# Kernel tuning notes

Hardware: AMD Instinct MI355X
Metric: run time of the kernel (lower is better)

The kernel has to match this reference:

```python
"""Hybrid bidirectional encoder trunk: 4 interleaved layers (multi-scale pooling mixer / 2-D neighbourhood attention), each followed by a squared-ReLU MLP, pre-RMSNorm, plain residuals, final RMSNorm.
The same parameter arrays are applied to two request groups.
Inputs:  x_prompt (BATCH, SEQ, D_MODEL), x_sample (DEC_BATCH, DEC_SEQ, D_MODEL), weights.
Outputs: (y_prompt (BATCH, SEQ, D_MODEL), y_sample (DEC_BATCH, DEC_SEQ, D_MODEL)).
"""
import jax, jax.numpy as jnp
from jax import lax
import numpy as np

D_MODEL = 1024
BATCH = 32
SEQ = 2048
DEPTH = 4
DEC_BATCH = 16
DEC_SEQ = 4096

GRID_W = 64
N_MIXERS = 2
POOL_WINDOWS = (2, 4, 8, 16)
N_POOL_GROUPS = 4
POOL_GROUP = D_MODEL // N_POOL_GROUPS
N_HEADS = 16
HEAD_DIM = D_MODEL // N_HEADS
WIN_ROWS = 8
WIN_COLS = 16
Q_BLOCK_COLS = 16
K_BLOCK_COLS = Q_BLOCK_COLS + WIN_COLS
N_COL_BLOCKS = GRID_W // Q_BLOCK_COLS
D_FF = 4 * D_MODEL
RMS_EPS = 1e-6
NEG_INF = -1e30
N_POOL_LAYERS = (DEPTH + 1) // 2
N_ATTN_LAYERS = DEPTH // 2


def rms_norm(x, g):
    xf = x.astype(jnp.float32)
    y = xf * lax.rsqrt(jnp.mean(xf * xf, axis=-1, keepdims=True) + RMS_EPS)
    return (y * g.astype(jnp.float32)).astype(x.dtype)


def pool_mixer(h, w_groups, scale):
    b, s, _ = h.shape
    hg = h.reshape(b, s, N_POOL_GROUPS, POOL_GROUP).astype(jnp.float32)
    cs = jnp.concatenate([jnp.zeros((b, 1, N_POOL_GROUPS, POOL_GROUP), jnp.float32),
                          jnp.cumsum(hg, axis=1)], axis=1)
    t = jnp.arange(s)[:, None]
    w = jnp.array(POOL_WINDOWS, dtype=jnp.int32)[None, :]
    lo = jnp.clip(t - w // 2, 0, s - 1)
    hi = jnp.clip(t + w // 2 - 1, 0, s - 1)
    g_idx = jnp.arange(N_POOL_GROUPS)[None, :]
    window_sum = cs[:, hi + 1, g_idx, :] - cs[:, lo, g_idx, :]
    count = (hi - lo + 1).astype(jnp.float32)[None, :, :, None]
    pooled = (window_sum / count - hg).astype(h.dtype)
    mixed = jnp.einsum('bsgc,gcd->bsgd', pooled, w_groups)
    return mixed.reshape(b, s, D_MODEL) * scale


def _column_structure():
    qc = np.arange(GRID_W).reshape(N_COL_BLOCKS, Q_BLOCK_COLS)
    kb_start = np.clip(np.arange(N_COL_BLOCKS) * Q_BLOCK_COLS - WIN_COLS // 2, 0, GRID_W - K_BLOCK_COLS)
    kc = kb_start[:, None] + np.arange(K_BLOCK_COLS)[None, :]
    win_start = np.clip(qc - WIN_COLS // 2, 0, GRID_W - WIN_COLS)
    col_valid = (kc[:, None, :] >= win_start[:, :, None]) & (kc[:, None, :] < win_start[:, :, None] + WIN_COLS)
    dc_idx = np.clip(kc[:, None, :] - qc[:, :, None] + WIN_COLS - 1, 0, 2 * WIN_COLS - 2)
    return kc, col_valid, dc_idx


def neighborhood_attention(h, w_qkv, w_o, rpb):
    b, s, _ = h.shape
    rows = s // GRID_W
    kr = min(WIN_ROWS, rows)
    qkv = h @ w_qkv
    q, k, v = jnp.split(qkv, 3, axis=-1)
    q = q.reshape(b, rows, GRID_W, N_HEADS, HEAD_DIM) * (HEAD_DIM ** -0.5)
    k = k.reshape(b, rows, GRID_W, N_HEADS, HEAD_DIM)
    v = v.reshape(b, rows, GRID_W, N_HEADS, HEAD_DIM)
    kc_np, col_valid_np, dc_idx_np = _column_structure()
    kc = jnp.asarray(kc_np)
    col_valid = jnp.asarray(col_valid_np)[:, :, None, :]
    dc_idx = jnp.asarray(dc_idx_np)[:, :, None, :]

    def row_block(args):
        r, q_row = args
        r0 = jnp.clip(r - kr // 2, 0, rows - kr)
        k_rows = lax.dynamic_slice_in_dim(k, r0, kr, axis=1)
        v_rows = lax.dynamic_slice_in_dim(v, r0, kr, axis=1)
        k_blk = k_rows[:, :, kc]
        v_blk = v_rows[:, :, kc]
        qb = q_row.reshape(b, N_COL_BLOCKS, Q_BLOCK_COLS, N_HEADS, HEAD_DIM)
        sc = jnp.einsum('bjqhd,brjchd->bhjqrc', qb, k_blk,
                        preferred_element_type=jnp.float32)
        dr_idx = (r0 + jnp.arange(kr) - r + WIN_ROWS - 1)[None, None, :, None]
        bias = rpb[:, dr_idx, dc_idx]
        sc = jnp.where(col_valid, sc + bias[None].astype(jnp.float32), NEG_INF)
        p = jax.nn.softmax(sc, axis=(-2, -1)).astype(v.dtype)
        o = jnp.einsum('bhjqrc,brjchd->bjqhd', p, v_blk)
        return o.reshape(b, GRID_W, D_MODEL)

    out = lax.map(row_block, (jnp.arange(rows), jnp.moveaxis(q, 1, 0)))
    out = jnp.moveaxis(out, 0, 1).reshape(b, s, D_MODEL)
    return out @ w_o


def trunk(x, norm_mix, pool_w, pool_scale, w_qkv, rpb, w_o, norm_mlp, w_up, w_down, norm_final):
    for i in range(DEPTH):
        h = rms_norm(x, norm_mix[i])
        j = i // N_MIXERS
        if i % N_MIXERS == 0:
            x = x + pool_mixer(h, pool_w[j], pool_scale[j])
        else:
            x = x + neighborhood_attention(h, w_qkv[j], w_o[j], rpb[j])
        h = rms_norm(x, norm_mlp[i])
        x = x + jnp.square(jax.nn.relu(h @ w_up[i])) @ w_down[i]
    return rms_norm(x, norm_final)


def setup_inputs(seed: int = 0) -> dict:
    key = jax.random.key(seed)
    ks = jax.random.split(key, 12)
    f32 = jnp.float32
    return {
        "x_prompt": jax.random.normal(ks[0], (BATCH, SEQ, D_MODEL), f32),
        "x_sample": jax.random.normal(ks[1], (DEC_BATCH, DEC_SEQ, D_MODEL), f32),
        "norm_mix": 1.0 + 0.02 * jax.random.normal(ks[2], (DEPTH, D_MODEL), f32),
        "pool_w": jax.random.normal(ks[3], (N_POOL_LAYERS, N_POOL_GROUPS, POOL_GROUP, POOL_GROUP), f32) * POOL_GROUP ** -0.5,
        "pool_scale": 1.0 + 0.02 * jax.random.normal(ks[4], (N_POOL_LAYERS, D_MODEL), f32),
        "w_qkv": jax.random.normal(ks[5], (N_ATTN_LAYERS, D_MODEL, 3 * D_MODEL), f32) * D_MODEL ** -0.5,
        "rpb": 0.1 * jax.random.normal(ks[6], (N_ATTN_LAYERS, N_HEADS, 2 * WIN_ROWS - 1, 2 * WIN_COLS - 1), f32),
        "w_o": jax.random.normal(ks[7], (N_ATTN_LAYERS, D_MODEL, D_MODEL), f32) * D_MODEL ** -0.5,
        "norm_mlp": 1.0 + 0.02 * jax.random.normal(ks[8], (DEPTH, D_MODEL), f32),
        "w_up": jax.random.normal(ks[9], (DEPTH, D_MODEL, D_FF), f32) * D_MODEL ** -0.5,
        "w_down": jax.random.normal(ks[10], (DEPTH, D_FF, D_MODEL), f32) * D_FF ** -0.5,
        "norm_final": 1.0 + 0.02 * jax.random.normal(ks[11], (D_MODEL,), f32),
    }


def reference(x_prompt, x_sample, norm_mix, pool_w, pool_scale, w_qkv, rpb, w_o, norm_mlp, w_up, w_down, norm_final):
    y_prompt = trunk(x_prompt, norm_mix, pool_w, pool_scale, w_qkv, rpb, w_o, norm_mlp, w_up, w_down, norm_final)
    y_sample = trunk(x_sample, norm_mix, pool_w, pool_scale, w_qkv, rpb, w_o, norm_mlp, w_up, w_down, norm_final)
    return (y_prompt, y_sample)
```

## Files before the change

kernel.hip:

```cpp
#include <hip/hip_runtime.h>
#include <hip/hip_cooperative_groups.h>
#include <cstdio>
#include <cstdint>
namespace cg = cooperative_groups;
namespace pg8 {
#define PG8_LAS __attribute__((address_space(3)))
typedef unsigned short bf16_t;
typedef short bf16x8 __attribute__((ext_vector_type(8)));
typedef float f32x4 __attribute__((ext_vector_type(4)));
typedef unsigned u32x4 __attribute__((ext_vector_type(4)));
constexpr int BM = 256, BK = 64, HALF = 128, HTB = HALF * BK * 2  , STAGE_BYTES = 8 * HTB, NXCD = 8, WGM = 8;

__host__ __device__ __forceinline__ int lds_byte(int r, int c) { const int st = (r >> 4) * 2 + (c >> 5), rr = r & 15, cc = c & 31, ob = rr * 64 + cc * 2; return st * 1024 + (ob ^ (((ob >> 9) & 1) << 5)); }
__host__ __device__ __forceinline__ void stage_rc(int b, int& R, int& C) { const int st = b / 1024, sb = b % 1024, swz = sb ^ (((sb >> 9) & 1) << 5); R = (st >> 1) * 16 + swz / 64; C = (st & 1) * 32 + (swz % 64) / 2; }
__host__ __device__ __forceinline__ int perm32(int rho) { const int n = rho >> 4, i = rho & 15; return 8 * (i >> 2) + 4 * n + (i & 3); }

struct Unit { int pm, pn; };
struct Gemm { const bf16_t* A; const bf16_t* Bt; int M, N, K; size_t a_pn_stride; };

struct StaticOrder {
    int nM, nN, nwg, G, c;
    __host__ __device__ void init(int M, int N, int G_, int c_) { nM = M / BM; nN = N / BM; nwg = nM * nN; G = G_; c = c_; }
    __host__ __device__ bool next(int i, Unit& u) const {
        const long L = (long)i * G + c; if (L >= nwg) return false;
        int wgid = (int)L; { const int q = nwg / NXCD, r = nwg % NXCD, xcd = wgid % NXCD, off = wgid / NXCD; wgid = (xcd < r ? xcd * (q + 1) : r * (q + 1) + (xcd - r) * q) + off; }
        const int nig = WGM * nN, gid = wgid / nig, fm = gid * WGM, gsz = (nM - fm) < WGM ? (nM - fm) : WGM;
        u.pm = fm + ((wgid % nig) % gsz); u.pn = (wgid % nig) / gsz; return true;
    }
    __device__ __forceinline__ void a_ready(const Unit&) const {}
    __device__ __forceinline__ void done(const Unit&) const {}
};

__device__ __forceinline__ unsigned cvt_pk_bf16(float lo, float hi) { unsigned r; asm volatile("v_cvt_pk_bf16_f32 %0, %1, %2" : "=v"(r) : "v"(lo), "v"(hi)); return r; }
typedef float f32x2 __attribute__((ext_vector_type(2)));
template <int ACT, bool RS> struct EpiBf16 {
    static constexpr bool PERM = true, AFTER_DRAIN = false;
    bf16_t* O; int ldc; int split_cols; size_t split_stride; float scale0; const float* st;
    __device__ __forceinline__ void operator()(const f32x4 (&acc)[2][2][4][2], const Unit& u, int wr, int wc, int fr, int fq) const {
        const int row0 = u.pm * BM + wr * 64 + fr; int colt = u.pn * BM; bf16_t* base = O;
        float sc = 1.f; if (split_cols) { const int t = colt / split_cols; base += (size_t)t * split_stride; colt -= t * split_cols; if (t == 0) sc = scale0; }
        const int col0 = colt + wc * 32 + 8 * fq;
#pragma unroll
        for (int ai = 0; ai < 2; ++ai)
#pragma unroll
            for (int m = 0; m < 4; ++m) { const int row = row0 + ai * HALF + m * 16; bf16_t* rowp = base + (size_t)row * ldc + col0;
                float f = sc;
                if (RS) { const f32x4 pv = *(const f32x4*)(st + (size_t)row * 16 + 4 * fq); float ss = (pv[0] + pv[1]) + (pv[2] + pv[3]); ss += __shfl_xor(ss, 16); ss += __shfl_xor(ss, 32);
                    const float r = __builtin_amdgcn_rsqf(ss * (1.0f / 1024.0f) + 1e-6f); f *= (ACT == 2) ? r * r : r; }
#pragma unroll
                for (int bj = 0; bj < 2; ++bj) { f32x4 v0 = acc[ai][bj][m][0], v1 = acc[ai][bj][m][1];
                    if (ACT == 2) {
#pragma unroll
                        for (int e = 0; e < 4; ++e) { const float a = fmaxf(v0[e], 0.f), b = fmaxf(v1[e], 0.f); v0[e] = a * a; v1[e] = b * b; } }
                    v0 = v0 * f; v1 = v1 * f; u32x4 w; w.x = cvt_pk_bf16(v0[0], v0[1]); w.y = cvt_pk_bf16(v0[2], v0[3]); w.z = cvt_pk_bf16(v1[0], v1[1]); w.w = cvt_pk_bf16(v1[2], v1[3]);
                    *(u32x4*)(rowp + bj * HALF) = w; } }
    }
};
struct EpiRes {
    static constexpr bool PERM = true, AFTER_DRAIN = false;
    const float* base; float* out; bf16_t* xn; float* st; int ldc;
    __device__ __forceinline__ void operator()(const f32x4 (&acc)[2][2][4][2], const Unit& u, int wr, int wc, int fr, int fq) const {
        const int col0 = u.pn * BM + wc * 32 + 8 * fq;
#pragma unroll
        for (int ai = 0; ai < 2; ++ai)
#pragma unroll
            for (int m = 0; m < 4; ++m) { const int row = u.pm * BM + ai * HALF + wr * 64 + m * 16 + fr; const size_t off = (size_t)row * ldc + col0; float ss = 0.f;
#pragma unroll
                for (int bj = 0; bj < 2; ++bj) {
                    const f32x4 o0 = *(const f32x4*)(base + off + bj * HALF) + acc[ai][bj][m][0], o1 = *(const f32x4*)(base + off + bj * HALF + 4) + acc[ai][bj][m][1];
                    *(f32x4*)(out + off + bj * HALF) = o0; *(f32x4*)(out + off + bj * HALF + 4) = o1;
                    if (xn) { u32x4 w; w.x = cvt_pk_bf16(o0[0], o0[1]); w.y = cvt_pk_bf16(o0[2], o0[3]); w.z = cvt_pk_bf16(o1[0], o1[1]); w.w = cvt_pk_bf16(o1[2], o1[3]);
                        *(u32x4*)(xn + off + bj * HALF) = w;
                        ss += (o0[0] * o0[0] + o0[1] * o0[1]) + (o0[2] * o0[2] + o0[3] * o0[3]) + (o1[0] * o1[0] + o1[1] * o1[1]) + (o1[2] * o1[2] + o1[3] * o1[3]); } }
                if (xn) { ss += __shfl_xor(ss, 16); ss += __shfl_xor(ss, 32); if (fq == 0) st[(size_t)row * 16 + u.pn * 4 + wc] = ss; } }
    }
};
template <class Epi, class Sched, bool ALIGN_EPI = false, bool SP2 = false>
__device__ __forceinline__ void gemm_phase(PG8_LAS unsigned char* lds, const Gemm g, const Sched& S, const Epi& E, const int tid_in) {
    const int tid = tid_in, wid = __builtin_amdgcn_readfirstlane(tid >> 6), lane = tid & 63, wr = wid >> 2, wc = wid & 3, fr = lane & 15, fq = lane >> 4;
    const int K = g.K, nt = K / BK;
    unsigned voffA[2], voffB[2];
#pragma unroll
    for (int i = 0; i < 2; ++i) { int R, C; stage_rc(tid * 16 + i * 8192, R, C); const int Rb = Epi::PERM ? ((R & ~31) + perm32(R & 31)) : R;
        voffA[i] = (unsigned)(R * K + C) * 2u; voffB[i] = (unsigned)(Rb * K + C) * 2u; }
    const size_t kstep = (size_t)(BK * 2);
    const size_t hstep = (size_t)HALF * K * 2;
    const size_t tstep = 2 * hstep;
    const unsigned ldsw = (unsigned)wid * 1024u;
    const int aoff = lds_byte(wr * 64 + fr, fq * 8), boff = lds_byte(wc * 32 + fr, fq * 8);
#define PG8_SA(b, h) (((b) * 2 + (h)) * HTB)
#define PG8_SB(b, h) ((4 + (b) * 2 + (h)) * HTB)
#define PG8_STAGE(bufoff, gbase, voff) do { _Pragma("unroll") for (int _i = 0; _i < 2; ++_i) \
        __builtin_amdgcn_global_load_lds((const unsigned*)((const char*)(gbase) + (voff)[_i]), (PG8_LAS unsigned*)(lds + (bufoff) + ldsw + _i * 8192), 16, 0, 0); } while (0)
#define PG8_LDA(dst, b, h) do { _Pragma("unroll") for (int m = 0; m < 4; ++m) _Pragma("unroll") for (int k = 0; k < 2; ++k) dst[m][k] = *(const PG8_LAS bf16x8*)(lds + PG8_SA(b, h) + aoff + m * 2048 + k * 1024); } while (0)
#define PG8_LDB(dst, b, h) do { _Pragma("unroll") for (int n = 0; n < 2; ++n) _Pragma("unroll") for (int k = 0; k < 2; ++k) dst[n][k] = *(const PG8_LAS bf16x8*)(lds + PG8_SB(b, h) + boff + n * 2048 + k * 1024); } while (0)
#define PG8_MMA(ai, bj, At, Bt) do { __builtin_amdgcn_s_setprio(1); _Pragma("unroll") for (int m = 0; m < 4; ++m) _Pragma("unroll") for (int n = 0; n < 2; ++n) _Pragma("unroll") for (int k = 0; k < 2; ++k) \
        acc[ai][bj][m][n] = __builtin_amdgcn_mfma_f32_16x16x32_bf16(Bt[n][k], At[m][k], acc[ai][bj][m][n], 0, 0, 0); __builtin_amdgcn_s_setprio(0); } while (0)
// ... 125 lines not shown
constexpr size_t WS_PG = WS_XN + (size_t)CH * D * 2;
constexpr size_t WS_ACT = WS_PG + (size_t)CH * D * 2;
constexpr size_t WS_CTL = 0, CTL_ZERO_BYTES = 65536;
constexpr size_t WS_STAT = 86 * MiB;
static_assert(WS_STAT + 2 * (size_t)CH * 64 <= WS_XN, "stat arrays");
constexpr size_t WS_END = WS_ACT + (size_t)CH * FF * 2;
static_assert(WS_XN >= WS_WDN + 32 * MiB && WS_END <= 1024 * MiB, "d_ws map");

constexpr int RING_BYTES = 131072;
constexpr int BIAS_OFF = RING_BYTES;
constexpr int MISC_OFF = RING_BYTES + 4096;
constexpr int LDS_BYTES = 147456;

#define GAS __attribute__((address_space(1)))
#define LAS __attribute__((address_space(3)))
typedef unsigned short bf16;
typedef unsigned v4u __attribute__((ext_vector_type(4)));
typedef unsigned v2u __attribute__((ext_vector_type(2)));
typedef float f32x4 __attribute__((ext_vector_type(4)));
typedef short bf16x8 __attribute__((ext_vector_type(8)));
typedef short s16x4 __attribute__((ext_vector_type(4)));
#define LDS_WAIT() asm volatile("s_waitcnt lgkmcnt(0)" ::: "memory")
__device__ __forceinline__ unsigned f2bf(float f) { unsigned u = __builtin_bit_cast(unsigned, f); return (u + 0x7fffu + ((u >> 16) & 1u)) >> 16; }
__device__ __forceinline__ unsigned pk2(float lo, float hi) { return f2bf(lo) | (f2bf(hi) << 16); }
__device__ __forceinline__ float bf2f(unsigned short b) { return __builtin_bit_cast(float, (unsigned)b << 16); }
__device__ __forceinline__ float wave_sum(float v) {
#pragma unroll
    for (int o = 1; o < 64; o <<= 1) v += __shfl_xor(v, o);
    return v;
}

__device__ __forceinline__ void transpose_item(const float* W, int K, int N, bf16* WT, int row_off, const float* nscale, const float* kscale, LAS float* scr, int item, int lane) {
    const int nblk = N / 32, kb = item / nblk, nb = item % nblk, k0 = 64 * kb, n0 = 32 * nb;
#pragma unroll 8
    for (int i = 0; i < 32; ++i) { const int kk = 2 * i + (lane >> 5); scr[kk * 33 + (lane & 31)] = W[(size_t)(k0 + kk) * N + n0 + (lane & 31)]; }
    LDS_WAIT(); asm volatile("" ::: "memory");
    const int c = lane & 7;
    float ks[8];
#pragma unroll
    for (int e = 0; e < 8; ++e) ks[e] = kscale ? kscale[k0 + 8 * c + e] : 1.f;
#pragma unroll
    for (int j = 0; j < 4; ++j) { const int n = (lane >> 3) + 8 * j; const LAS float* s = scr + (8 * c) * 33 + n;
        const float sc = nscale ? nscale[n0 + n] : 1.f;
        v4u o; o.x = pk2(s[0 * 33] * sc * ks[0], s[1 * 33] * sc * ks[1]); o.y = pk2(s[2 * 33] * sc * ks[2], s[3 * 33] * sc * ks[3]); o.z = pk2(s[4 * 33] * sc * ks[4], s[5 * 33] * sc * ks[5]); o.w = pk2(s[6 * 33] * sc * ks[6], s[7 * 33] * sc * ks[7]);
        *(GAS v4u*)(WT + (size_t)(row_off + n0 + n) * K + k0 + 8 * c) = o; }
    LDS_WAIT(); asm volatile("" ::: "memory");
}
// ... 29 lines not shown
        for (int j = 0; j < 4; ++j) { v[j] = xr[64 * j]; s += (v[j].x * v[j].x + v[j].y * v[j].y) + (v[j].z * v[j].z + v[j].w * v[j].w); }
        const float r = 1.0f / sqrtf(wave_sum(s) * (1.f / D) + RMS_EPS);
        GAS v2u* o8 = (GAS v2u*)(o + (size_t)m * D) + lane;
#pragma unroll
        for (int j = 0; j < 4; ++j) { v2u w; w.x = pk2(v[j].x * r * g[j].x, v[j].y * r * g[j].y); w.y = pk2(v[j].z * r * g[j].z, v[j].w * r * g[j].w); o8[64 * j] = w; }
    }
}
__device__ __forceinline__ void norm_rows_f32_inplace(float* x, const float* gain, int nrows, int gw, int NGW, int lane) {
    f32x4 g[4];
#pragma unroll
    for (int j = 0; j < 4; ++j) g[j] = *((const f32x4*)gain + lane + 64 * j);
    for (int m = gw; m < nrows; m += NGW) {
        GAS f32x4* xr = (GAS f32x4*)(x + (size_t)m * D) + lane;
        f32x4 v[4]; float s = 0.f;
#pragma unroll
        for (int j = 0; j < 4; ++j) { v[j] = xr[64 * j]; s += (v[j].x * v[j].x + v[j].y * v[j].y) + (v[j].z * v[j].z + v[j].w * v[j].w); }
        const float r = 1.0f / sqrtf(wave_sum(s) * (1.f / D) + RMS_EPS);
#pragma unroll
        for (int j = 0; j < 4; ++j) xr[64 * j] = v[j] * r * g[j];
    }
}

constexpr int PT = 32, PROWS = 48;
__device__ __forceinline__ void pool_phase(LAS unsigned char* lds, const float* x, const float* gain, bf16* Pg, int seq_len, int vcu, int G, int tid, int wave, int lane) {
    f32x4 g[4];
#pragma unroll
    for (int j = 0; j < 4; ++j) g[j] = *((const f32x4*)gain + lane + 64 * j);
    const int grp = tid >> 7, w = 2 << grp, hw = w >> 1;
    for (int tile = vcu; tile < CH / PT; tile += G) {
        const int m0 = tile * PT;
        const int sb = m0 / seq_len * seq_len;
        const int t0 = m0 - sb;
        for (int i = wave; i < PROWS; i += NWAVES) {
            const int t = t0 - 8 + i;
            if (t < 0 || t >= seq_len) continue;
            const GAS f32x4* xr = (const GAS f32x4*)(x + (size_t)(sb + t) * D) + lane;
            f32x4 v[4]; float s = 0.f;
#pragma unroll
            for (int j = 0; j < 4; ++j) { v[j] = xr[64 * j]; s += (v[j].x * v[j].x + v[j].y * v[j].y) + (v[j].z * v[j].z + v[j].w * v[j].w); }
            const float r = 1.0f / sqrtf(wave_sum(s) * (1.f / D) + RMS_EPS);
            LAS v2u* hr = (LAS v2u*)(lds + i * 2048) + lane;
#pragma unroll
            for (int j = 0; j < 4; ++j) { v2u o; o.x = pk2(v[j].x * r * g[j].x, v[j].y * r * g[j].y); o.y = pk2(v[j].z * r * g[j].z, v[j].w * r * g[j].w); hr[64 * j] = o; }
        }
        __syncthreads();
        const LAS unsigned* hcol = (const LAS unsigned*)lds + tid;
        GAS unsigned* po = (GAS unsigned*)(Pg + (size_t)grp * CH * 256 + (size_t)m0 * 256) + (tid & 127);
        for (int tt = 0; tt < PT; ++tt) {
            const int t = t0 + tt;
            const int lo = max(t - hw, 0), hi = min(t + hw - 1, seq_len - 1);
            float s0 = 0.f, s1 = 0.f;
            for (int q = lo; q <= hi; ++q) { const unsigned u = hcol[(q - t0 + 8) * 512]; s0 += __builtin_bit_cast(float, u << 16); s1 += __builtin_bit_cast(float, u & 0xffff0000u); }
            const unsigned uc = hcol[(tt + 8) * 512];
            const float inv = 1.0f / (float)(hi - lo + 1);
            po[(size_t)tt * 128] = pk2(s0 * inv - __builtin_bit_cast(float, uc << 16), s1 * inv - __builtin_bit_cast(float, uc & 0xffff0000u));
        }
        __syncthreads();
    }
}

#define RLX_AGENT __ATOMIC_RELAXED, __HIP_MEMORY_SCOPE_AGENT
#define XB_TMO      128
#define XB_XCNT(j)  (256  + 64 * (j))
#define XB_XSUB(j)  (1280 + 64 * (j))
#define XB_XGEN(j)  (2304 + 64 * (j))
#define XB_TOP      3328
#define XB_TOPGEN   3392
#define XCD_BAR_WORDS 3456
#define XB_SPIN_CAP (1u << 18)

__device__ __forceinline__ unsigned xb_ld(unsigned* p)              { return __hip_atomic_load(p, __ATOMIC_RELAXED, __HIP_MEMORY_SCOPE_AGENT); }
__device__ __forceinline__ unsigned xb_add(unsigned* p, unsigned v) { return __hip_atomic_fetch_add(p, v, __ATOMIC_RELAXED, __HIP_MEMORY_SCOPE_AGENT); }
__device__ __forceinline__ unsigned xb_xcc_id() { return (unsigned)__builtin_amdgcn_s_getreg((3 << 11) | 20) & 0xFu; }
#define XB_SPIN(cond, bar) do { unsigned _sp = 0; while (cond) { __builtin_amdgcn_s_sleep(1); \
    if ((++_sp & 255u) == 0u) { if (xb_ld(&(bar)[XB_TMO])) break; if (_sp > XB_SPIN_CAP) { atomicAdd(&(bar)[XB_TMO], 1u); break; } } } } while (0)

struct XcdBarrier {
    unsigned* bar; unsigned x;
// ... 29 lines not shown
        if (nloc == 0u) { xcd_barrier_complete(bar, b.x, nloc, nx); b.st[0] = nloc; b.st[1] = nx; }
        const unsigned old = xb_add(&bar[XB_XSUB(b.x)], 1u);
        const unsigned gen = old / nloc;
        if (old + 1u == (gen + 1u) * nloc) {
            __builtin_amdgcn_fence(__ATOMIC_RELEASE, "agent");
            asm volatile("s_waitcnt vmcnt(0)" ::: "memory");
            const unsigned og = xb_add(&bar[XB_TOP], 1u);
            const unsigned tg = og / nx;
            if (og + 1u == (tg + 1u) * nx) xb_add(&bar[XB_TOPGEN], 1u);
            else XB_SPIN(xb_ld(&bar[XB_TOPGEN]) == tg, bar);
            __builtin_amdgcn_fence(__ATOMIC_ACQUIRE, "agent");
            xb_add(&bar[XB_XGEN(b.x)], 1u);
            asm volatile("s_waitcnt vmcnt(0)" ::: "memory");
        } else {
            XB_SPIN(xb_ld(&bar[XB_XGEN(b.x)]) == gen, bar);
            __builtin_amdgcn_fence(__ATOMIC_ACQUIRE, "agent");
            asm volatile("s_waitcnt vmcnt(0)" ::: "memory");
        }
    }
    __syncthreads();
}


__device__ __forceinline__ s16x4 vtr(const LAS unsigned char* p) { return __builtin_bit_cast(s16x4, __builtin_amdgcn_ds_read_tr16_b64_v4i16((LAS s16x4*)p)); }
__device__ __forceinline__ void attn_phase(LAS unsigned char* lds, bf16* Qb, const bf16* Kb, const bf16* Vb, const float* rpb_l, int seq_len, int G, int bx, int tid, int wave, int lane) {
    const int fr = lane & 15, fq = lane >> 4;
    const int rows = seq_len >> 6, rows_shift = (seq_len == 2048) ? 5 : 6;
    constexpr int NI = (CH / 64) * 8;
    int nx, xc, lc, per;
    if ((G & 7) == 0) { nx = G >> 3; xc = bx & 7; lc = bx >> 3; per = NI >> 3; } else { nx = G; xc = 0; lc = bx; per = NI; }
    LAS float* bias = (LAS float*)(lds + BIAS_OFF);
    const int qb = wave & 3, hh = wave >> 2;
    const int qc = (qb < 3) ? (8 + 16 * qb + fr) : (fr < 8 ? fr : 48 + fr);
    const int a0 = (qb < 3) ? qb : 0, a1 = (qb < 3) ? qb + 1 : 3;
    const int wst = min(max(qc - 8, 0), 48);
    const int q4 = (lane & 15) >> 2, p4 = lane & 3;
    for (int loc = lc; loc < per; loc += nx) {
        const int id = xc * per + loc;
        const int r = id & (rows - 1), bh = id >> rows_shift, hp = bh & 7, b = bh >> 3;
        const int tb = b * seq_len;
        const int r0 = min(max(r - 4, 0), rows - 8);
        for (int k = tid; k < 930; k += NWAVES * 64) bias[k] = rpb_l[hp * 930 + k] * LOG2E;
        {
            v4u vv[16];
#pragma unroll
            for (int p = 0; p < 16; ++p) { const int kr = p >> 1, c = (p & 1) * 32 + (tid >> 4);
                vv[p] = *(const GAS v4u*)(Vb + (size_t)(tb + (r0 + kr) * 64 + c) * D + hp * 128 + (tid & 15) * 8); }
#pragma unroll
            for (int p = 0; p < 16; ++p) { const int kr = p >> 1, c = (p & 1) * 32 + (tid >> 4), ch = tid & 15;
                const int img = (c >> 4) * 4 + (kr >> 1), rho = 8 * ((c & 15) >> 2) + 4 * (kr & 1) + (c & 3);
                *(LAS v4u*)(lds + img * 8192 + 256 * rho + 16 * (ch ^ (((rho & 3) << 2) | ((rho >> 2) & 3)))) = vv[p]; }
        }
        __syncthreads();
        const int h = 2 * hp + hh;
        const size_t qoff = (size_t)(tb + r * 64 + qc) * D + h * 64;
        const bf16x8 qf0 = *(const GAS bf16x8*)(Qb + qoff + 8 * fq), qf1 = *(const GAS bf16x8*)(Qb + qoff + 32 + 8 * fq);
        f32x4 S[8][2];
        float mx = -3.0e38f;
        const bf16* kbase = Kb + (size_t)(tb + r0 * 64 + fr) * D + h * 64 + 8 * fq;
        bf16x8 kf[2][2][2];
        const LAS float* bptr[2][4];
#pragma unroll
        for (int ai = 0; ai < 2; ++ai)
#pragma unroll
            for (int i = 0; i < 4; ++i) { const int kc = 16 * (ai ? a1 : a0) + 4 * fq + i; bptr[ai][i] = bias + hh * 465 + (r0 - r + 7) * 31 + min(max(kc - qc + 15, 0), 30); }
#pragma unroll
        for (int ai = 0; ai < 2; ++ai) { const bf16* kp = kbase + (size_t)(16 * (ai ? a1 : a0)) * D; kf[0][ai][0] = *(const GAS bf16x8*)kp; kf[0][ai][1] = *(const GAS bf16x8*)(kp + 32); }
#pragma unroll
        for (int kr = 0; kr < 8; ++kr) {
            if (kr < 7) {
#pragma unroll
                for (int ai = 0; ai < 2; ++ai) { const bf16* kp = kbase + (size_t)((kr + 1) * 64 + 16 * (ai ? a1 : a0)) * D; kf[(kr + 1) & 1][ai][0] = *(const GAS bf16x8*)kp; kf[(kr + 1) & 1][ai][1] = *(const GAS bf16x8*)(kp + 32); }
            }
#pragma unroll
            for (int ai = 0; ai < 2; ++ai) {
                const int a = ai ? a1 : a0;
                f32x4 z = {0.f, 0.f, 0.f, 0.f};
                z = __builtin_amdgcn_mfma_f32_16x16x32_bf16(kf[kr & 1][ai][0], qf0, z, 0, 0, 0);
                z = __builtin_amdgcn_mfma_f32_16x16x32_bf16(kf[kr & 1][ai][1], qf1, z, 0, 0, 0);
#pragma unroll
                for (int i = 0; i < 4; ++i) { const int kc = 16 * a + 4 * fq + i;
                    const bool valid = (kc >= wst) && (kc < wst + 16);
                    z[i] = valid ? z[i] + bptr[ai][i][kr * 31] : -1.0e30f; mx = fmaxf(mx, z[i]); }
                S[kr][ai] = z;
            }
            __builtin_amdgcn_sched_barrier(0);
        }
        mx = fmaxf(mx, __shfl_xor(mx, 16)); mx = fmaxf(mx, __shfl_xor(mx, 32));
        float sum = 0.f;
#pragma unroll
        for (int kr = 0; kr < 8; ++kr)
#pragma unroll
            for (int ai = 0; ai < 2; ++ai)
#pragma unroll
                for (int i = 0; i < 4; ++i) { const float p = __builtin_amdgcn_exp2f(S[kr][ai][i] - mx); S[kr][ai][i] = p; sum += p; }
        sum += __shfl_xor(sum, 16); sum += __shfl_xor(sum, 32);
        f32x4 O[4];
#pragma unroll
        for (int c = 0; c < 4; ++c) O[c] = (f32x4){0.f, 0.f, 0.f, 0.f};
        const LAS unsigned char* vb[2][2][4];
#pragma unroll
        for (int ai = 0; ai < 2; ++ai)
#pragma unroll
            for (int t = 0; t < 2; ++t)
#pragma unroll
                for (int c = 0; c < 4; ++c) { const int rho = 8 * fq + 4 * t + q4, chn = 2 * (4 * hh + c) + (p4 >> 1);
                    vb[ai][t][c] = lds + (ai ? a1 : a0) * 32768 + 256 * rho + 16 * (chn ^ (((rho & 3) << 2) | ((rho >> 2) & 3))) + 8 * (p4 & 1); }
#pragma unroll
        for (int u = 0; u < 4; ++u) {
#pragma unroll
            for (int ai = 0; ai < 2; ++ai) {
                v4u pw; pw.x = pk2(S[2 * u][ai][0], S[2 * u][ai][1]); pw.y = pk2(S[2 * u][ai][2], S[2 * u][ai][3]); pw.z = pk2(S[2 * u + 1][ai][0], S[2 * u + 1][ai][1]); pw.w = pk2(S[2 * u + 1][ai][2], S[2 * u + 1][ai][3]);
                const bf16x8 pf = __builtin_bit_cast(bf16x8, pw);
#pragma unroll
                for (int c = 0; c < 4; ++c) {
                    const s16x4 v0 = vtr(vb[ai][0][c] + u * 8192), v1 = vtr(vb[ai][1][c] + u * 8192);
                    const bf16x8 vf = __builtin_shufflevector(v0, v1, 0, 1, 2, 3, 4, 5, 6, 7);
                    O[c] = __builtin_amdgcn_mfma_f32_16x16x32_bf16(vf, pf, O[c], 0, 0, 0);
                }
            }
            __builtin_amdgcn_sched_barrier(0);
        }
        const float inv = 1.0f / sum;
#pragma unroll
        for (int c = 0; c < 4; ++c) { v2u w; w.x = pk2(O[c][0] * inv, O[c][1] * inv); w.y = pk2(O[c][2] * inv, O[c][3] * inv);
            *(GAS v2u*)(Qb + qoff + 16 * c + 4 * fq) = w; }
        __syncthreads();
    }
}

enum { K_POOL = 1, K_GEMM_RES = 3, K_GEMM_QKV = 4, K_GEMM_UP = 5, K_ATTN = 6, K_FINAL = 7 };
enum { F_A_X = 1, F_A_IN = 2, F_AUX_X = 4, F_AUX_IN = 8 };
struct Ph { int kind, flags, N, K; const void* A; const void* B; void* C; const void* aux; float* st; float* stz; unsigned long long a_pn_stride, pad; };
constexpr int PPC = 19;
struct Args { Ptrs p; Ph tab[PPC]; };
__global__ void __launch_bounds__(NWAVES * 64, 2) fwd_megakernel(Args args) {
    extern __shared__ __attribute__((aligned(16))) unsigned char lds_raw[];
    cg::grid_group grid = cg::this_grid();
    LAS unsigned char* lds = (LAS unsigned char*)lds_raw;
    volatile LAS unsigned* MISC = (volatile LAS unsigned*)(lds + MISC_OFF);
    for (int u = threadIdx.x; u < 32; u += NWAVES * 64) MISC[u] = 0u;
    __syncthreads();
    const XcdBarrier bar = xcd_barrier_post((unsigned*)(args.p.ws + WS_CTL), MISC + 8);
    {
        const int tid = threadIdx.x, lane = tid & 63, wave = __builtin_amdgcn_readfirstlane(tid >> 6);
        const int G = gridDim.x, bx = blockIdx.x;
        const int vcu = (G % 8 == 0) ? (bx % 8) * (G / 8) + bx / 8 : bx;
        prologue(args.p, lds, vcu * NWAVES + wave, G * NWAVES, wave, lane);
    }
    grid.sync();

    for (int ph = 0; ph < NCHUNK * PPC; ++ph) {
        int tid = threadIdx.x; asm volatile("" : "+v"(tid));
        int G = gridDim.x, bx = blockIdx.x; asm volatile("" : "+s"(G), "+s"(bx));
        const int lane = tid & 63, wave = __builtin_amdgcn_readfirstlane(tid >> 6);
        const int vcu = (G % 8 == 0) ? (bx % 8) * (G / 8) + bx / 8 : bx;
        const int gw = vcu * NWAVES + wave, NGW = G * NWAVES;
        const int ck = ph / PPC, idx = ph - ck * PPC;
        const Ph d = args.tab[idx];
        const int tok0 = ck * CH, grp = tok0 / GROUP_TOK, seq_len = grp ? 4096 : 2048;
        const float* xin = args.p.x_in[grp] + (size_t)(tok0 - grp * GROUP_TOK) * D;
        float* X = args.p.out + (size_t)tok0 * D;
        const void* A = (d.flags & F_A_X) ? (const void*)X : (d.flags & F_A_IN) ? (const void*)xin : d.A;
        const void* aux = (d.flags & F_AUX_X) ? (const void*)X : (d.flags & F_AUX_IN) ? (const void*)xin : d.aux;
        if (d.stz) for (int i = vcu * (NWAVES * 64) + tid; i < CH; i += G * NWAVES * 64) d.stz[i] = 0.f;
        switch (d.kind) {
        case K_POOL: pool_phase(lds, (const float*)A, (const float*)aux, (bf16*)d.C, seq_len, vcu, G, tid, wave, lane); break;
        case K_GEMM_RES: { pg8::Gemm g{(const bf16*)A, (const bf16*)d.B, CH, d.N, d.K, (size_t)d.a_pn_stride}; pg8::StaticOrder S; S.init(CH, d.N, G, bx);
            pg8::EpiRes E{(const float*)aux, X, (bf16*)d.C, d.st, D};
            pg8::gemm_phase<pg8::EpiRes, pg8::StaticOrder, PG8_ALIGN, PG8_SP2>(lds, g, S, E, tid); } break;
        case K_GEMM_QKV: { pg8::Gemm g{(const bf16*)A, (const bf16*)d.B, CH, d.N, d.K, 0}; pg8::StaticOrder S; S.init(CH, d.N, G, bx);
            pg8::EpiBf16<0, true> E{(bf16*)d.C, D, D, (size_t)CH * D, 0.125f * LOG2E, d.st};
            pg8::gemm_phase<pg8::EpiBf16<0, true>, pg8::StaticOrder, PG8_ALIGN, PG8_SP2>(lds, g, S, E, tid); } break;
        case K_GEMM_UP: { pg8::Gemm g{(const bf16*)A, (const bf16*)d.B, CH, d.N, d.K, 0}; pg8::StaticOrder S; S.init(CH, d.N, G, bx);
            pg8::EpiBf16<2, true> E{(bf16*)d.C, FF, 0, 0, 1.f, d.st};
            pg8::gemm_phase<pg8::EpiBf16<2, true>, pg8::StaticOrder, PG8_ALIGN, PG8_SP2>(lds, g, S, E, tid); } break;
        case K_ATTN: attn_phase(lds, (bf16*)d.C, (const bf16*)d.C + (size_t)CH * D, (const bf16*)d.C + 2 * (size_t)CH * D, (const float*)aux, seq_len, G, bx, tid, wave, lane); break;
        default: norm_rows_f32_inplace(X, (const float*)aux, CH, gw, NGW, lane); break;
        }
        if (d.kind != K_FINAL) xcd_barrier(bar);
    }
}

extern "C" void kernel_launch(void* const* d_in, const int* in_sizes, int n_in, void* d_out, int out_size, void* d_ws, size_t ws_size, hipStream_t stream) {
    static int grid = 0;
    if (grid == 0) {
        if (n_in != 12 || in_sizes[0] != GROUP_TOK * D || in_sizes[1] != GROUP_TOK * D || out_size != NTOK * D || ws_size < WS_END) {
            fprintf(stderr, "kernel_launch: unexpected shapes (n_in %d, out %d, ws %zu < %zu); nothing launched\n", n_in, out_size, ws_size, (size_t)WS_END); grid = -1; return; }
        int dev = 0, cus = 0, per_cu = 0;
        if (hipGetDevice(&dev) != hipSuccess || hipDeviceGetAttribute(&cus, hipDeviceAttributeMultiprocessorCount, dev) != hipSuccess) { fprintf(stderr, "kernel_launch: device query failed\n"); grid = -1; return; }
        if (hipFuncSetAttribute((const void*)fwd_megakernel, hipFuncAttributeMaxDynamicSharedMemorySize, LDS_BYTES) != hipSuccess) { fprintf(stderr, "kernel_launch: hipFuncSetAttribute failed\n"); grid = -1; return; }
        if (hipOccupancyMaxActiveBlocksPerMultiprocessor(&per_cu, (const void*)fwd_megakernel, NWAVES * 64, LDS_BYTES) != hipSuccess || per_cu < 1) { fprintf(stderr, "kernel_launch: occupancy query gave %d\n", per_cu); per_cu = 1; }
        (void)hipGetLastError();
        grid = cus * per_cu;
    }
    if (grid < 0) return;
    if (hipMemsetAsync((char*)d_ws + WS_CTL, 0, CTL_ZERO_BYTES, stream) != hipSuccess) { fprintf(stderr, "kernel_launch: hipMemsetAsync failed\n"); return; }
    Args a{};
    Ptrs& p = a.p;
    p.x_in[0] = (const float*)d_in[0]; p.x_in[1] = (const float*)d_in[1]; p.norm_mix = (const float*)d_in[2]; p.pool_w = (const float*)d_in[3]; p.pool_scale = (const float*)d_in[4];
    p.w_qkv = (const float*)d_in[5]; p.rpb = (const float*)d_in[6]; p.w_o = (const float*)d_in[7]; p.norm_mlp = (const float*)d_in[8]; p.w_up = (const float*)d_in[9];
    p.w_down = (const float*)d_in[10]; p.norm_final = (const float*)d_in[11]; p.out = (float*)d_out; p.ws = (unsigned char*)d_ws;
    unsigned char* ws = (unsigned char*)d_ws;
// ... 26 lines not shown
```

Measured before the change: 14.43 ms.

## Prefetch epilogue loads, pipeline attention across tiles, add K-plane layout and pooling fast path

The GEMM epilogues now batch their row-stat and residual loads ahead of compute behind sched barriers. The QKV epilogue writes the K plane in a head-sliced layout so attention can read K contiguously. The attention phase prefetches Q, K and bias for the next work item while the current one finishes, stages V with global_load_lds, and precomputes the masks. The pooling phase double-buffers row loads across tiles and uses a sliding-window fast path for interior tiles; pk2 switches to a compiler bf16 conversion. Together these aim to hide memory latency and cut redundant ALU work, at the cost of more registers and a new K layout that every reader must agree on.

```diff
diff --git a/kernel.hip b/kernel.hip
--- a/kernel.hip
+++ b/kernel.hip
@@ -38,14 +38,24 @@
     bf16_t* O; int ldc; int split_cols; size_t split_stride; float scale0; const float* st;
     __device__ __forceinline__ void operator()(const f32x4 (&acc)[2][2][4][2], const Unit& u, int wr, int wc, int fr, int fq) const {
         const int row0 = u.pm * BM + wr * 64 + fr; int colt = u.pn * BM; bf16_t* base = O;
-        float sc = 1.f; if (split_cols) { const int t = colt / split_cols; base += (size_t)t * split_stride; colt -= t * split_cols; if (t == 0) sc = scale0; }
+        float sc = 1.f; bool kplane = false;
+        if (split_cols) { const int t = colt / split_cols; base += (size_t)t * split_stride; colt -= t * split_cols; if (t == 0) sc = scale0; kplane = (t == 1); }
+        const size_t kprows = split_stride / 1024;
         const int col0 = colt + wc * 32 + 8 * fq;
+        f32x4 pv[2][4];
+        if (RS) {
+#pragma unroll
+            for (int ai = 0; ai < 2; ++ai)
+#pragma unroll
+                for (int m = 0; m < 4; ++m) pv[ai][m] = *(const f32x4*)(st + (size_t)(row0 + ai * HALF + m * 16) * 16 + 4 * fq);
+            __builtin_amdgcn_sched_barrier(0);
+        }
 #pragma unroll
         for (int ai = 0; ai < 2; ++ai)
 #pragma unroll
             for (int m = 0; m < 4; ++m) { const int row = row0 + ai * HALF + m * 16; bf16_t* rowp = base + (size_t)row * ldc + col0;
                 float f = sc;
-                if (RS) { const f32x4 pv = *(const f32x4*)(st + (size_t)row * 16 + 4 * fq); float ss = (pv[0] + pv[1]) + (pv[2] + pv[3]); ss += __shfl_xor(ss, 16); ss += __shfl_xor(ss, 32);
+                if (RS) { float ss = (pv[ai][m][0] + pv[ai][m][1]) + (pv[ai][m][2] + pv[ai][m][3]); ss += __shfl_xor(ss, 16); ss += __shfl_xor(ss, 32);
                     const float r = __builtin_amdgcn_rsqf(ss * (1.0f / 1024.0f) + 1e-6f); f *= (ACT == 2) ? r * r : r; }
 #pragma unroll
                 for (int bj = 0; bj < 2; ++bj) { f32x4 v0 = acc[ai][bj][m][0], v1 = acc[ai][bj][m][1];
@@ -53,7 +63,8 @@
 #pragma unroll
                         for (int e = 0; e < 4; ++e) { const float a = fmaxf(v0[e], 0.f), b = fmaxf(v1[e], 0.f); v0[e] = a * a; v1[e] = b * b; } }
                     v0 = v0 * f; v1 = v1 * f; u32x4 w; w.x = cvt_pk_bf16(v0[0], v0[1]); w.y = cvt_pk_bf16(v0[2], v0[3]); w.z = cvt_pk_bf16(v1[0], v1[1]); w.w = cvt_pk_bf16(v1[2], v1[3]);
-                    *(u32x4*)(rowp + bj * HALF) = w; } }
+                    if (kplane) *(u32x4*)(base + ((size_t)(((colt >> 6) + 2 * bj + (wc >> 1)) * 8 + (wc & 1) * 4 + fq) * kprows + row) * 8) = w;
+                    else *(u32x4*)(rowp + bj * HALF) = w; } }
     }
 };
 struct EpiRes {
@@ -62,17 +73,25 @@
     __device__ __forceinline__ void operator()(const f32x4 (&acc)[2][2][4][2], const Unit& u, int wr, int wc, int fr, int fq) const {
         const int col0 = u.pn * BM + wc * 32 + 8 * fq;
 #pragma unroll
-        for (int ai = 0; ai < 2; ++ai)
+        for (int ai = 0; ai < 2; ++ai) {
+            f32x4 bs[4][2][2];
+#pragma unroll
+            for (int m = 0; m < 4; ++m) { const size_t off = (size_t)(u.pm * BM + ai * HALF + wr * 64 + m * 16 + fr) * ldc + col0;
+#pragma unroll
+                for (int bj = 0; bj < 2; ++bj) { bs[m][bj][0] = *(const f32x4*)(base + off + bj * HALF); bs[m][bj][1] = *(const f32x4*)(base + off + bj * HALF + 4); } }
+            __builtin_amdgcn_sched_barrier(0);
 #pragma unroll
             for (int m = 0; m < 4; ++m) { const int row = u.pm * BM + ai * HALF + wr * 64 + m * 16 + fr; const size_t off = (size_t)row * ldc + col0; float ss = 0.f;
 #pragma unroll
                 for (int bj = 0; bj < 2; ++bj) {
-                    const f32x4 o0 = *(const f32x4*)(base + off + bj * HALF) + acc[ai][bj][m][0], o1 = *(const f32x4*)(base + off + bj * HALF + 4) + acc[ai][bj][m][1];
+                    const f32x4 o0 = bs[m][bj][0] + acc[ai][bj][m][0], o1 = bs[m][bj][1] + acc[ai][bj][m][1];
                     *(f32x4*)(out + off + bj * HALF) = o0; *(f32x4*)(out + off + bj * HALF + 4) = o1;
                     if (xn) { u32x4 w; w.x = cvt_pk_bf16(o0[0], o0[1]); w.y = cvt_pk_bf16(o0[2], o0[3]); w.z = cvt_pk_bf16(o1[0], o1[1]); w.w = cvt_pk_bf16(o1[2], o1[3]);
                         *(u32x4*)(xn + off + bj * HALF) = w;
                         ss += (o0[0] * o0[0] + o0[1] * o0[1]) + (o0[2] * o0[2] + o0[3] * o0[3]) + (o1[0] * o1[0] + o1[1] * o1[1]) + (o1[2] * o1[2] + o1[3] * o1[3]); } }
                 if (xn) { ss += __shfl_xor(ss, 16); ss += __shfl_xor(ss, 32); if (fq == 0) st[(size_t)row * 16 + u.pn * 4 + wc] = ss; } }
+            __builtin_amdgcn_sched_barrier(0);
+        }
     }
 };
 template <class Epi, class Sched, bool ALIGN_EPI = false, bool SP2 = false>
@@ -244,7 +263,8 @@
 typedef short s16x4 __attribute__((ext_vector_type(4)));
 #define LDS_WAIT() asm volatile("s_waitcnt lgkmcnt(0)" ::: "memory")
 __device__ __forceinline__ unsigned f2bf(float f) { unsigned u = __builtin_bit_cast(unsigned, f); return (u + 0x7fffu + ((u >> 16) & 1u)) >> 16; }
-__device__ __forceinline__ unsigned pk2(float lo, float hi) { return f2bf(lo) | (f2bf(hi) << 16); }
+typedef float f32x2_t __attribute__((ext_vector_type(2))); typedef __bf16 bf16x2_t __attribute__((ext_vector_type(2)));
+__device__ __forceinline__ unsigned pk2(float lo, float hi) { f32x2_t v = {lo, hi}; bf16x2_t b = __builtin_convertvector(v, bf16x2_t); return __builtin_bit_cast(unsigned, b); }
 __device__ __forceinline__ float bf2f(unsigned short b) { return __builtin_bit_cast(float, (unsigned)b << 16); }
 __device__ __forceinline__ float wave_sum(float v) {
 #pragma unroll
@@ -320,30 +340,55 @@
 }
 
 constexpr int PT = 32, PROWS = 48;
+typedef float f32x2v __attribute__((ext_vector_type(2)));
+__device__ __forceinline__ f32x2v bfpair(unsigned u) { return (f32x2v){__builtin_bit_cast(float, u << 16), __builtin_bit_cast(float, u & 0xffff0000u)}; }
+template <int W> __device__ __forceinline__ void pool_rows_interior(const LAS unsigned* hcol, GAS unsigned* po) {
+    constexpr int HW = W / 2; constexpr float INV = 1.0f / (float)W;
+    f32x2v s = {0.f, 0.f};
+#pragma unroll
+    for (int o = -HW; o < HW; ++o) s += bfpair(hcol[(8 + o) * 512]);
+#pragma unroll
+    for (int tt = 0; tt < PT; ++tt) {
+        const f32x2v c = bfpair(hcol[(8 + tt) * 512]);
+        const f32x2v p = s * INV - c;
+        po[(size_t)tt * 128] = pk2(p.x, p.y);
+        if (tt + 1 < PT) s += bfpair(hcol[(8 + tt + HW) * 512]) - bfpair(hcol[(8 + tt - HW) * 512]);
+    }
+}
+__device__ __forceinline__ void pool_load_rows(f32x4 (&v)[6][4], const float* x, int m0, int seq_len, int wave, int lane) {
+    const int sb = m0 / seq_len * seq_len, t0 = m0 - sb;
+#pragma unroll
+    for (int k = 0; k < 6; ++k) { const int t = min(max(t0 - 8 + wave + NWAVES * k, 0), seq_len - 1);
+        const GAS f32x4* xr = (const GAS f32x4*)(x + (size_t)(sb + t) * D) + lane;
+#pragma unroll
+        for (int j = 0; j < 4; ++j) v[k][j] = xr[64 * j]; }
+}
 __device__ __forceinline__ void pool_phase(LAS unsigned char* lds, const float* x, const float* gain, bf16* Pg, int seq_len, int vcu, int G, int tid, int wave, int lane) {
     f32x4 g[4];
 #pragma unroll
     for (int j = 0; j < 4; ++j) g[j] = *((const f32x4*)gain + lane + 64 * j);
-    const int grp = tid >> 7, w = 2 << grp, hw = w >> 1;
+    const int grp = wave >> 1, w = 2 << grp, hw = w >> 1;
+    f32x4 v[6][4];
+    if (vcu < CH / PT) pool_load_rows(v, x, vcu * PT, seq_len, wave, lane);
     for (int tile = vcu; tile < CH / PT; tile += G) {
         const int m0 = tile * PT;
         const int sb = m0 / seq_len * seq_len;
         const int t0 = m0 - sb;
-        for (int i = wave; i < PROWS; i += NWAVES) {
-            const int t = t0 - 8 + i;
-            if (t < 0 || t >= seq_len) continue;
-            const GAS f32x4* xr = (const GAS f32x4*)(x + (size_t)(sb + t) * D) + lane;
-            f32x4 v[4]; float s = 0.f;
-#pragma unroll
-            for (int j = 0; j < 4; ++j) { v[j] = xr[64 * j]; s += (v[j].x * v[j].x + v[j].y * v[j].y) + (v[j].z * v[j].z + v[j].w * v[j].w); }
+#pragma unroll
+        for (int k = 0; k < 6; ++k) { float s = 0.f;
+#pragma unroll
+            for (int j = 0; j < 4; ++j) s += (v[k][j].x * v[k][j].x + v[k][j].y * v[k][j].y) + (v[k][j].z * v[k][j].z + v[k][j].w * v[k][j].w);
             const float r = 1.0f / sqrtf(wave_sum(s) * (1.f / D) + RMS_EPS);
-            LAS v2u* hr = (LAS v2u*)(lds + i * 2048) + lane;
-#pragma unroll
-            for (int j = 0; j < 4; ++j) { v2u o; o.x = pk2(v[j].x * r * g[j].x, v[j].y * r * g[j].y); o.y = pk2(v[j].z * r * g[j].z, v[j].w * r * g[j].w); hr[64 * j] = o; }
-        }
+            LAS v2u* hr = (LAS v2u*)(lds + (wave + NWAVES * k) * 2048) + lane;
+#pragma unroll
+            for (int j = 0; j < 4; ++j) { v2u o; o.x = pk2(v[k][j].x * r * g[j].x, v[k][j].y * r * g[j].y); o.y = pk2(v[k][j].z * r * g[j].z, v[k][j].w * r * g[j].w); hr[64 * j] = o; } }
         __syncthreads();
+        if (tile + G < CH / PT) { pool_load_rows(v, x, (tile + G) * PT, seq_len, wave, lane); __builtin_amdgcn_sched_barrier(0); }
         const LAS unsigned* hcol = (const LAS unsigned*)lds + tid;
         GAS unsigned* po = (GAS unsigned*)(Pg + (size_t)grp * CH * 256 + (size_t)m0 * 256) + (tid & 127);
+        if (t0 >= 8 && t0 + PT + 8 <= seq_len) {
+            switch (grp) { case 0: pool_rows_interior<2>(hcol, po); break; case 1: pool_rows_interior<4>(hcol, po); break; case 2: pool_rows_interior<8>(hcol, po); break; default: pool_rows_interior<16>(hcol, po); break; }
+        } else {
         for (int tt = 0; tt < PT; ++tt) {
             const int t = t0 + tt;
             const int lo = max(t - hw, 0), hi = min(t + hw - 1, seq_len - 1);
@@ -352,6 +397,7 @@
             const unsigned uc = hcol[(tt + 8) * 512];
             const float inv = 1.0f / (float)(hi - lo + 1);
             po[(size_t)tt * 128] = pk2(s0 * inv - __builtin_bit_cast(float, uc << 16), s1 * inv - __builtin_bit_cast(float, uc & 0xffff0000u));
+        }
         }
         __syncthreads();
     }
@@ -427,6 +473,7 @@
 }
 
 
+__device__ __forceinline__ unsigned cvtpk(float lo, float hi) { return pk2(lo, hi); }
 __device__ __forceinline__ s16x4 vtr(const LAS unsigned char* p) { return __builtin_bit_cast(s16x4, __builtin_amdgcn_ds_read_tr16_b64_v4i16((LAS s16x4*)p)); }
 __device__ __forceinline__ void attn_phase(LAS unsigned char* lds, bf16* Qb, const bf16* Kb, const bf16* Vb, const float* rpb_l, int seq_len, int G, int bx, int tid, int wave, int lane) {
     const int fr = lane & 15, fq = lane >> 4;
@@ -440,55 +487,63 @@
     const int a0 = (qb < 3) ? qb : 0, a1 = (qb < 3) ? qb + 1 : 3;
     const int wst = min(max(qc - 8, 0), 48);
     const int q4 = (lane & 15) >> 2, p4 = lane & 3;
+    float madd[2][4];
+#pragma unroll
+    for (int ai = 0; ai < 2; ++ai)
+#pragma unroll
+        for (int i = 0; i < 4; ++i) { const int kc = 16 * (ai ? a1 : a0) + 4 * fq + i; madd[ai][i] = ((kc >= wst) && (kc < wst + 16)) ? 0.f : -1.0e30f; }
+    int voff[4];
+#pragma unroll
+    for (int i3 = 0; i3 < 4; ++i3) voff[i3] = (lane >> 4) * D + (((lane & 15) ^ (((lane >> 4) << 2) | i3)) * 8);
+    if (lc >= per) return;
+    int id = xc * per + lc;
+    int r = id & (rows - 1), hp = (id >> rows_shift) & 7, tb = (id >> (rows_shift + 3)) * seq_len, r0 = min(max(r - 4, 0), rows - 8);
+    bf16x8 qf0, qf1, kf[4][2][2];
+    float bnext[2];
+#define ATT_PREFETCH() do { \
+        const int h_ = 2 * hp + hh; const size_t qo_ = (size_t)(tb + r * 64 + qc) * D + h_ * 64; \
+        qf0 = *(const GAS bf16x8*)(Qb + qo_ + 8 * fq); qf1 = *(const GAS bf16x8*)(Qb + qo_ + 32 + 8 * fq); \
+        const bf16* kb_ = Kb + ((size_t)(h_ * 8 + fq) * CH + (tb + r0 * 64 + fr)) * 8; \
+        _Pragma("unroll") for (int kr = 0; kr < 4; ++kr) _Pragma("unroll") for (int ai = 0; ai < 2; ++ai) { const bf16* kp = kb_ + (kr * 64 + 16 * (ai ? a1 : a0)) * 8; kf[kr][ai][0] = *(const GAS bf16x8*)kp; kf[kr][ai][1] = *(const GAS bf16x8*)(kp + (size_t)4 * CH * 8); } \
+        bnext[0] = rpb_l[hp * 930 + tid] * LOG2E; bnext[1] = (tid + 512 < 930) ? rpb_l[hp * 930 + tid + 512] * LOG2E : 0.f; } while (0)
+#define ATT_BIAS_WRITE() do { bias[tid] = bnext[0]; if (tid + 512 < 930) bias[tid + 512] = bnext[1]; } while (0)
+    ATT_PREFETCH();
+    ATT_BIAS_WRITE();
     for (int loc = lc; loc < per; loc += nx) {
-        const int id = xc * per + loc;
-        const int r = id & (rows - 1), bh = id >> rows_shift, hp = bh & 7, b = bh >> 3;
-        const int tb = b * seq_len;
-        const int r0 = min(max(r - 4, 0), rows - 8);
-        for (int k = tid; k < 930; k += NWAVES * 64) bias[k] = rpb_l[hp * 930 + k] * LOG2E;
-        {
-            v4u vv[16];
-#pragma unroll
-            for (int p = 0; p < 16; ++p) { const int kr = p >> 1, c = (p & 1) * 32 + (tid >> 4);
-                vv[p] = *(const GAS v4u*)(Vb + (size_t)(tb + (r0 + kr) * 64 + c) * D + hp * 128 + (tid & 15) * 8); }
-#pragma unroll
-            for (int p = 0; p < 16; ++p) { const int kr = p >> 1, c = (p & 1) * 32 + (tid >> 4), ch = tid & 15;
-                const int img = (c >> 4) * 4 + (kr >> 1), rho = 8 * ((c & 15) >> 2) + 4 * (kr & 1) + (c & 3);
-                *(LAS v4u*)(lds + img * 8192 + 256 * rho + 16 * (ch ^ (((rho & 3) << 2) | ((rho >> 2) & 3)))) = vv[p]; }
-        }
-        __syncthreads();
         const int h = 2 * hp + hh;
         const size_t qoff = (size_t)(tb + r * 64 + qc) * D + h * 64;
-        const bf16x8 qf0 = *(const GAS bf16x8*)(Qb + qoff + 8 * fq), qf1 = *(const GAS bf16x8*)(Qb + qoff + 32 + 8 * fq);
+        const bf16* kbase = Kb + ((size_t)(h * 8 + fq) * CH + (tb + r0 * 64 + fr)) * 8;
+        const int drb = r0 - r + 7;
+        __syncthreads();
+        {
+            const int a = wave >> 1, ub = (wave & 1) * 2;
+#pragma unroll
+            for (int i = 0; i < 16; ++i) { const int kr = 2 * (ub + (i >> 3)) + (i & 1), cb = 16 * a + 4 * ((i & 7) >> 1);
+                const bf16* src = Vb + (size_t)(tb + (r0 + kr) * 64 + cb) * D + hp * 128 + voff[i & 3];
+                __builtin_amdgcn_global_load_lds((const unsigned*)src, (LAS unsigned*)(lds + (wave * 16 + i) * 1024), 16, 0, 0); }
+        }
         f32x4 S[8][2];
         float mx = -3.0e38f;
-        const bf16* kbase = Kb + (size_t)(tb + r0 * 64 + fr) * D + h * 64 + 8 * fq;
-        bf16x8 kf[2][2][2];
         const LAS float* bptr[2][4];
 #pragma unroll
         for (int ai = 0; ai < 2; ++ai)
 #pragma unroll
-            for (int i = 0; i < 4; ++i) { const int kc = 16 * (ai ? a1 : a0) + 4 * fq + i; bptr[ai][i] = bias + hh * 465 + (r0 - r + 7) * 31 + min(max(kc - qc + 15, 0), 30); }
-#pragma unroll
-        for (int ai = 0; ai < 2; ++ai) { const bf16* kp = kbase + (size_t)(16 * (ai ? a1 : a0)) * D; kf[0][ai][0] = *(const GAS bf16x8*)kp; kf[0][ai][1] = *(const GAS bf16x8*)(kp + 32); }
+            for (int i = 0; i < 4; ++i) { const int kc = 16 * (ai ? a1 : a0) + 4 * fq + i; bptr[ai][i] = bias + hh * 465 + drb * 31 + min(max(kc - qc + 15, 0), 30); }
 #pragma unroll
         for (int kr = 0; kr < 8; ++kr) {
-            if (kr < 7) {
-#pragma unroll
-                for (int ai = 0; ai < 2; ++ai) { const bf16* kp = kbase + (size_t)((kr + 1) * 64 + 16 * (ai ? a1 : a0)) * D; kf[(kr + 1) & 1][ai][0] = *(const GAS bf16x8*)kp; kf[(kr + 1) & 1][ai][1] = *(const GAS bf16x8*)(kp + 32); }
-            }
 #pragma unroll
             for (int ai = 0; ai < 2; ++ai) {
-                const int a = ai ? a1 : a0;
                 f32x4 z = {0.f, 0.f, 0.f, 0.f};
-                z = __builtin_amdgcn_mfma_f32_16x16x32_bf16(kf[kr & 1][ai][0], qf0, z, 0, 0, 0);
-                z = __builtin_amdgcn_mfma_f32_16x16x32_bf16(kf[kr & 1][ai][1], qf1, z, 0, 0, 0);
-#pragma unroll
-                for (int i = 0; i < 4; ++i) { const int kc = 16 * a + 4 * fq + i;
-                    const bool valid = (kc >= wst) && (kc < wst + 16);
-                    z[i] = valid ? z[i] + bptr[ai][i][kr * 31] : -1.0e30f; mx = fmaxf(mx, z[i]); }
+                z = __builtin_amdgcn_mfma_f32_16x16x32_bf16(kf[kr & 3][ai][0], qf0, z, 0, 0, 0);
+                z = __builtin_amdgcn_mfma_f32_16x16x32_bf16(kf[kr & 3][ai][1], qf1, z, 0, 0, 0);
+#pragma unroll
+                for (int i = 0; i < 4; ++i) { z[i] = (z[i] + bptr[ai][i][kr * 31]) + madd[ai][i]; mx = fmaxf(mx, z[i]); }
                 S[kr][ai] = z;
             }
+            if (kr < 4) {
+#pragma unroll
+                for (int ai = 0; ai < 2; ++ai) { const bf16* kp = kbase + ((kr + 4) * 64 + 16 * (ai ? a1 : a0)) * 8; kf[kr & 3][ai][0] = *(const GAS bf16x8*)kp; kf[kr & 3][ai][1] = *(const GAS bf16x8*)(kp + (size_t)4 * CH * 8); }
+            }
             __builtin_amdgcn_sched_barrier(0);
         }
         mx = fmaxf(mx, __shfl_xor(mx, 16)); mx = fmaxf(mx, __shfl_xor(mx, 32));
@@ -500,6 +555,18 @@
 #pragma unroll
                 for (int i = 0; i < 4; ++i) { const float p = __builtin_amdgcn_exp2f(S[kr][ai][i] - mx); S[kr][ai][i] = p; sum += p; }
         sum += __shfl_xor(sum, 16); sum += __shfl_xor(sum, 32);
+        bf16x8 pf[4][2];
+#pragma unroll
+        for (int u = 0; u < 4; ++u)
+#pragma unroll
+            for (int ai = 0; ai < 2; ++ai) { v4u pw; pw.x = cvtpk(S[2 * u][ai][0], S[2 * u][ai][1]); pw.y = cvtpk(S[2 * u][ai][2], S[2 * u][ai][3]); pw.z = cvtpk(S[2 * u + 1][ai][0], S[2 * u + 1][ai][1]); pw.w = cvtpk(S[2 * u + 1][ai][2], S[2 * u + 1][ai][3]);
+                pf[u][ai] = __builtin_bit_cast(bf16x8, pw); }
+        asm volatile("s_waitcnt vmcnt(0)" ::: "memory");
+        __syncthreads();
+        const int nloc = loc + nx; const bool has_next = nloc < per;
+        const int r_cur = r, tb_cur = tb;
+        if (has_next) { id = xc * per + nloc; r = id & (rows - 1); hp = (id >> rows_shift) & 7; tb = (id >> (rows_shift + 3)) * seq_len; r0 = min(max(r - 4, 0), rows - 8); ATT_PREFETCH(); }
+        (void)r_cur; (void)tb_cur;
         f32x4 O[4];
 #pragma unroll
         for (int c = 0; c < 4; ++c) O[c] = (f32x4){0.f, 0.f, 0.f, 0.f};
@@ -515,25 +582,25 @@
         for (int u = 0; u < 4; ++u) {
 #pragma unroll
             for (int ai = 0; ai < 2; ++ai) {
-                v4u pw; pw.x = pk2(S[2 * u][ai][0], S[2 * u][ai][1]); pw.y = pk2(S[2 * u][ai][2], S[2 * u][ai][3]); pw.z = pk2(S[2 * u + 1][ai][0], S[2 * u + 1][ai][1]); pw.w = pk2(S[2 * u + 1][ai][2], S[2 * u + 1][ai][3]);
-                const bf16x8 pf = __builtin_bit_cast(bf16x8, pw);
 #pragma unroll
                 for (int c = 0; c < 4; ++c) {
                     const s16x4 v0 = vtr(vb[ai][0][c] + u * 8192), v1 = vtr(vb[ai][1][c] + u * 8192);
                     const bf16x8 vf = __builtin_shufflevector(v0, v1, 0, 1, 2, 3, 4, 5, 6, 7);
-                    O[c] = __builtin_amdgcn_mfma_f32_16x16x32_bf16(vf, pf, O[c], 0, 0, 0);
+                    O[c] = __builtin_amdgcn_mfma_f32_16x16x32_bf16(vf, pf[u][ai], O[c], 0, 0, 0);
                 }
             }
             __builtin_amdgcn_sched_barrier(0);
         }
         const float inv = 1.0f / sum;
 #pragma unroll
-        for (int c = 0; c < 4; ++c) { v2u w; w.x = pk2(O[c][0] * inv, O[c][1] * inv); w.y = pk2(O[c][2] * inv, O[c][3] * inv);
+        for (int c = 0; c < 4; ++c) { v2u w; w.x = cvtpk(O[c][0] * inv, O[c][1] * inv); w.y = cvtpk(O[c][2] * inv, O[c][3] * inv);
             *(GAS v2u*)(Qb + qoff + 16 * c + 4 * fq) = w; }
-        __syncthreads();
-    }
-}
-
+        if (has_next) ATT_BIAS_WRITE();
+    }
+    __syncthreads();
+#undef ATT_PREFETCH
+#undef ATT_BIAS_WRITE
+}
 enum { K_POOL = 1, K_GEMM_RES = 3, K_GEMM_QKV = 4, K_GEMM_UP = 5, K_ATTN = 6, K_FINAL = 7 };
 enum { F_A_X = 1, F_A_IN = 2, F_AUX_X = 4, F_AUX_IN = 8 };
 struct Ph { int kind, flags, N, K; const void* A; const void* B; void* C; const void* aux; float* st; float* stz; unsigned long long a_pn_stride, pad; };
@@ -555,6 +622,7 @@
     }
     grid.sync();
 
+    int repflag = 0; (void)repflag;
     for (int ph = 0; ph < NCHUNK * PPC; ++ph) {
         int tid = threadIdx.x; asm volatile("" : "+v"(tid));
         int G = gridDim.x, bx = blockIdx.x; asm volatile("" : "+s"(G), "+s"(bx));
@@ -584,6 +652,9 @@
         default: norm_rows_f32_inplace(X, (const float*)aux, CH, gw, NGW, lane); break;
         }
         if (d.kind != K_FINAL) xcd_barrier(bar);
+#if defined(MK_REP)
+        if (d.kind == MK_REP && !repflag) { repflag = 1; ph -= (MK_REP == K_ATTN) ? 2 : 1; } else if (d.kind == MK_REP) repflag = 0;
+#endif
     }
 }
 
```

Result: faster. 13.57 ms (-5.9%).
